# Kernel tuning notes

Hardware: AMD Instinct MI355X
Metric: run time of the kernel (lower is better)

## Reference

```python
"""Hybrid streaming-encoder residual block (Hymba-style parallel head groups).

Input  x: (BATCH, SEQ, D_MODEL) float32.
Output y: (BATCH, SEQ, D_MODEL).

Per layer (Conformer macaron layout, pre-RMSNorm everywhere):
  h = h + 1/2 * SwiGLU_1(RMSNorm(h))
  h = h + W_out[ norm(FoX heads) || norm(gated short-conv channels) ]   (one combined input projection)
  h = h + 1/2 * SwiGLU_2(RMSNorm(h))
  h = RMSNorm(h)
N_META learned meta tokens are prepended before the first layer and dropped at the end.
All mixers are strictly causal per frame (forgetting attention: s <= t; depthwise conv: left-padded),
which implies chunk-causality for chunks of CHUNK frames; meta tokens lead every sequence.
"""
import jax, jax.numpy as jnp
from jax import lax
import numpy as np

D_MODEL = 1024
BATCH = 4
SEQ = 8192
DEPTH = 1

N_META = 16
D_MIX = D_MODEL
D_ATTN = D_MIX // 2
D_CONV = D_MIX - D_ATTN
ATTN_HEADS = 8
HEAD_DIM = D_ATTN // ATTN_HEADS
CONV_WIDTH = 3
D_FF = 2816
Q_BLOCK = 128
EPS = 1e-6
MIX_IN_SIZES = (D_ATTN, D_ATTN, D_ATTN, ATTN_HEADS, D_CONV, D_CONV, D_CONV)
MIX_IN_WIDTH = sum(MIX_IN_SIZES)
MIX_IN_SPLITS = tuple(int(s) for s in np.cumsum(MIX_IN_SIZES)[:-1])


def rmsnorm(x, g):
    xf = x.astype(jnp.float32)
    y = xf * lax.rsqrt(jnp.mean(xf * xf, axis=-1, keepdims=True) + EPS)
    return (y * g.astype(jnp.float32)).astype(x.dtype)


def swiglu(h, w_in, w_out):
    gate, up = jnp.split(h @ w_in, 2, axis=-1)
    return (jax.nn.silu(gate) * up) @ w_out


def forgetting_attention(q, k, v, f_logit, b_forget, q_norm, k_norm):
    """FoX: softmax(q.k/sqrt(d) + F[t] - F[s]) over s <= t, F = cumsum log sigmoid(forget logits).
    q, k, v: (b, l, D_ATTN); f_logit: (b, l, H). Returns (b, l, D_ATTN)."""
    b, l, _ = q.shape
    q = rmsnorm(q.reshape(b, l, ATTN_HEADS, HEAD_DIM), q_norm)
    k = rmsnorm(k.reshape(b, l, ATTN_HEADS, HEAD_DIM), k_norm)
    v = v.reshape(b, l, ATTN_HEADS, HEAD_DIM)
    log_f = jax.nn.log_sigmoid((f_logit + b_forget).astype(jnp.float32))
    cum = jnp.cumsum(log_f, axis=1)
    lp = -(-l // Q_BLOCK) * Q_BLOCK
    pad = lp - l
    nb = lp // Q_BLOCK
    pad4 = ((0, 0), (0, pad), (0, 0), (0, 0))
    qh = jnp.pad(q, pad4).transpose(0, 2, 1, 3).astype(jnp.float32)
    kh = jnp.pad(k, pad4).transpose(0, 2, 1, 3).astype(jnp.float32)
    vh = jnp.pad(v, pad4).transpose(0, 2, 1, 3)
    cum_h = jnp.pad(cum, ((0, 0), (0, pad), (0, 0))).transpose(0, 2, 1)
    q_blocks = qh.reshape(b, ATTN_HEADS, nb, Q_BLOCK, HEAD_DIM).transpose(2, 0, 1, 3, 4)
    cq_blocks = cum_h.reshape(b, ATTN_HEADS, nb, Q_BLOCK).transpose(2, 0, 1, 3)
    kpos = jnp.arange(lp)
    scale = HEAD_DIM ** -0.5

    def one_block(args):
        qb, cqb, blk = args
        s = jnp.einsum('bhqd,bhkd->bhqk', qb, kh) * scale \
            + cqb[..., :, None] - cum_h[..., None, :]
        qpos = blk * Q_BLOCK + jnp.arange(Q_BLOCK)
        s = jnp.where(kpos[None, :] <= qpos[:, None], s, -jnp.inf)
        p = jax.nn.softmax(s, axis=-1)
        return jnp.einsum('bhqk,bhkd->bhqd', p.astype(vh.dtype), vh)

    o = lax.map(one_block, (q_blocks, cq_blocks, jnp.arange(nb)))
    o = o.transpose(1, 0, 3, 2, 4).reshape(b, lp, D_ATTN)[:, :l]
    return o.astype(q.dtype)


def gated_short_conv(gate_b, gate_c, u, conv_w):
    """y = B * causal_depthwise_conv3(C * u); inputs (b, l, D_CONV), conv_w (CONV_WIDTH, D_CONV)."""
    z = gate_c * u
    l = z.shape[1]
    zp = jnp.pad(z, ((0, 0), (CONV_WIDTH - 1, 0), (0, 0)))
    y = sum(zp[:, i:i + l] * conv_w[i] for i in range(CONV_WIDTH))
    return gate_b * y


def token_mixing(h, w_mix_in, b_forget, q_norm, k_norm, conv_w, attn_out_norm, conv_out_norm, w_mix_out):
    proj = h @ w_mix_in
    q, k, v, f_logit, gate_b, gate_c, u = jnp.split(proj, MIX_IN_SPLITS, axis=-1)
    o_attn = forgetting_attention(q, k, v, f_logit, b_forget, q_norm, k_norm)
    o_conv = gated_short_conv(gate_b, gate_c, u, conv_w)
    merged = jnp.concatenate([rmsnorm(o_attn, attn_out_norm), rmsnorm(o_conv, conv_out_norm)], axis=-1)
    return merged @ w_mix_out


def setup_inputs(seed: int = 0) -> dict:
    key = jax.random.key(seed)
    ks = jax.random.split(key, 20)
    f32 = jnp.float32
    nrm = lambda k, shape, s: jax.random.normal(k, shape, f32) * s
    gain = lambda k, shape: 1.0 + 0.02 * jax.random.normal(k, shape, f32)
    L = DEPTH
    return {
        "x": jax.random.normal(ks[0], (BATCH, SEQ, D_MODEL), f32),
        "meta_tokens": nrm(ks[1], (N_META, D_MODEL), 1.0),
        "ffn1_norm": gain(ks[2], (L, D_MODEL)),
        "ffn1_w_in": nrm(ks[3], (L, D_MODEL, 2 * D_FF), D_MODEL ** -0.5),
        "ffn1_w_out": nrm(ks[4], (L, D_FF, D_MODEL), D_FF ** -0.5),
        "mix_norm": gain(ks[5], (L, D_MODEL)),
        "w_mix_in": nrm(ks[6], (L, D_MODEL, MIX_IN_WIDTH), D_MODEL ** -0.5),
        "b_forget": nrm(ks[7], (L, ATTN_HEADS), 0.1),
        "q_norm": gain(ks[8], (L, HEAD_DIM)),
        "k_norm": gain(ks[9], (L, HEAD_DIM)),
        "conv_w": nrm(ks[10], (L, CONV_WIDTH, D_CONV), CONV_WIDTH ** -0.5),
        "attn_out_norm": gain(ks[11], (L, D_ATTN)),
        "conv_out_norm": gain(ks[12], (L, D_CONV)),
        "w_mix_out": nrm(ks[13], (L, D_MIX, D_MODEL), D_MIX ** -0.5),
        "ffn2_norm": gain(ks[14], (L, D_MODEL)),
        "ffn2_w_in": nrm(ks[15], (L, D_MODEL, 2 * D_FF), D_MODEL ** -0.5),
        "ffn2_w_out": nrm(ks[16], (L, D_FF, D_MODEL), D_FF ** -0.5),
        "final_norm": gain(ks[17], (L, D_MODEL)),
    }


def reference(x, meta_tokens, ffn1_norm, ffn1_w_in, ffn1_w_out, mix_norm, w_mix_in, b_forget,
              q_norm, k_norm, conv_w, attn_out_norm, conv_out_norm, w_mix_out,
              ffn2_norm, ffn2_w_in, ffn2_w_out, final_norm):
    b = x.shape[0]
    meta = jnp.broadcast_to(meta_tokens[None].astype(x.dtype), (b, N_META, D_MODEL))
    h = jnp.concatenate([meta, x], axis=1)
    for i in range(DEPTH):
        h = h + 0.5 * swiglu(rmsnorm(h, ffn1_norm[i]), ffn1_w_in[i], ffn1_w_out[i])
        h = h + token_mixing(rmsnorm(h, mix_norm[i]), w_mix_in[i], b_forget[i], q_norm[i], k_norm[i],
                             conv_w[i], attn_out_norm[i], conv_out_norm[i], w_mix_out[i])
        h = h + 0.5 * swiglu(rmsnorm(h, ffn2_norm[i]), ffn2_w_in[i], ffn2_w_out[i])
        h = rmsnorm(h, final_norm[i])
    return h[:, N_META:]
```

## Files before the change

kernel.hip:

```cpp
#include <hip/hip_runtime.h>
#include <hip/hip_cooperative_groups.h>
#include <cstdio>
#include <cstdint>
#include <cmath>
namespace cg = cooperative_groups;
namespace pg8 {
#define PG8_LAS __attribute__((address_space(3)))
typedef unsigned short bf16_t;
typedef short bf16x8 __attribute__((ext_vector_type(8)));
typedef float f32x4 __attribute__((ext_vector_type(4)));
typedef unsigned u32x4 __attribute__((ext_vector_type(4)));
constexpr int BM = 256, BK = 64, HALF = 128, HTB = HALF * BK * 2  , STAGE_BYTES = 8 * HTB, NXCD = 8, WGM = 8;

__host__ __device__ __forceinline__ int lds_byte(int r, int c) { const int st = (r >> 4) * 2 + (c >> 5), rr = r & 15, cc = c & 31, ob = rr * 64 + cc * 2; return st * 1024 + (ob ^ (((ob >> 9) & 1) << 5)); }
__host__ __device__ __forceinline__ void stage_rc(int b, int& R, int& C) { const int st = b / 1024, sb = b % 1024, swz = sb ^ (((sb >> 9) & 1) << 5); R = (st >> 1) * 16 + swz / 64; C = (st & 1) * 32 + (swz % 64) / 2; }
__host__ __device__ __forceinline__ int perm32(int rho) { const int n = rho >> 4, i = rho & 15; return 8 * (i >> 2) + 4 * n + (i & 3); }

struct Unit { int pm, pn; };
struct Gemm { const bf16_t* A; const bf16_t* Bt; int M, N, K; };

struct StaticOrder {
    int nM, nN, nwg, G, c;
    __host__ __device__ void init(int M, int N, int G_, int c_) { nM = M / BM; nN = N / BM; nwg = nM * nN; G = G_; c = c_; }
    __host__ __device__ bool next(int i, Unit& u) const {
        const long L = (long)i * G + c; if (L >= nwg) return false;
        int wgid = (int)L; { const int q = nwg / NXCD, r = nwg % NXCD, xcd = wgid % NXCD, off = wgid / NXCD; wgid = (xcd < r ? xcd * (q + 1) : r * (q + 1) + (xcd - r) * q) + off; }
        const int nig = WGM * nN, gid = wgid / nig, fm = gid * WGM, gsz = (nM - fm) < WGM ? (nM - fm) : WGM;
        u.pm = fm + ((wgid % nig) % gsz); u.pn = (wgid % nig) / gsz; return true;
    }
    __device__ __forceinline__ void a_ready(const Unit&) const {}
    __device__ __forceinline__ void done(const Unit&) const {}
};

__device__ __forceinline__ unsigned cvt_pk_bf16(float lo, float hi) { unsigned r; asm volatile("v_cvt_pk_bf16_f32 %0, %1, %2" : "=v"(r) : "v"(lo), "v"(hi)); return r; }
typedef float f32x2 __attribute__((ext_vector_type(2)));
template <class Epi, class Sched, bool ALIGN_EPI = false, bool SP2 = false>
__device__ __forceinline__ void gemm_phase(PG8_LAS unsigned char* lds, const Gemm g, const Sched& S, const Epi& E) {
    const int tid = threadIdx.x, wid = __builtin_amdgcn_readfirstlane(tid >> 6), lane = tid & 63, wr = wid >> 2, wc = wid & 3, fr = lane & 15, fq = lane >> 4;
    const int K = g.K, nt = K / BK;
    unsigned voffA[2], voffB[2];
#pragma unroll
    for (int i = 0; i < 2; ++i) { int R, C; stage_rc(tid * 16 + i * 8192, R, C); const int Rb = Epi::PERM ? ((R & ~31) + perm32(R & 31)) : R;
        voffA[i] = (unsigned)(R * K + C) * 2u; voffB[i] = (unsigned)(Rb * K + C) * 2u; }
    const size_t kstep = (size_t)(BK * 2);
    const size_t hstep = (size_t)HALF * K * 2;
    const size_t tstep = 2 * hstep;
    const unsigned ldsw = (unsigned)wid * 1024u;
    const int aoff = lds_byte(wr * 64 + fr, fq * 8), boff = lds_byte(wc * 32 + fr, fq * 8);
#define PG8_SA(b, h) (((b) * 2 + (h)) * HTB)
#define PG8_SB(b, h) ((4 + (b) * 2 + (h)) * HTB)
#define PG8_STAGE(bufoff, gbase, voff) do { _Pragma("unroll") for (int _i = 0; _i < 2; ++_i) \
        __builtin_amdgcn_global_load_lds((const unsigned*)((const char*)(gbase) + (voff)[_i]), (PG8_LAS unsigned*)(lds + (bufoff) + ldsw + _i * 8192), 16, 0, 0); } while (0)
#define PG8_LDA(dst, b, h) do { _Pragma("unroll") for (int m = 0; m < 4; ++m) _Pragma("unroll") for (int k = 0; k < 2; ++k) dst[m][k] = *(const PG8_LAS bf16x8*)(lds + PG8_SA(b, h) + aoff + m * 2048 + k * 1024); } while (0)
// ... 208 lines not shown
                for (int m = 0; m < 4; ++m) {
                    const int row = row0 + ai * 128 + m * 16; const float rs = row_rstd(part, row);
                    float a[2][8]; float ss = 0.f;
#pragma unroll
                    for (int bj = 0; bj < 2; ++bj)
#pragma unroll
                        for (int i = 0; i < 8; ++i) { a[bj][i] = acc[ai][bj][m][i >> 2][i & 3] * rs; ss += a[bj][i] * a[bj][i]; }
                    ss += __shfl_xor(ss, 16); ss += __shfl_xor(ss, 32);
                    const float rr = 1.0f / sqrtf(ss * (1.0f / 64.0f) + EPS);
#pragma unroll
                    for (int bj = 0; bj < 2; ++bj) { u32x4 w;
                        w.x = cvtpk(a[bj][0] * rr * g[bj][0], a[bj][1] * rr * g[bj][1]); w.y = cvtpk(a[bj][2] * rr * g[bj][2], a[bj][3] * rr * g[bj][3]);
                        w.z = cvtpk(a[bj][4] * rr * g[bj][4], a[bj][5] * rr * g[bj][5]); w.w = cvtpk(a[bj][6] * rr * g[bj][6], a[bj][7] * rr * g[bj][7]);
                        *(u32x4*)(base + (size_t)row * DH + head * 64 + bj * 32 + 8 * fq) = w; }
                }
        } else if (pn < 8) {
            bf16_t* base = pn < 6 ? V : B; const int col0 = (pn & 1) * 256 + wc * 32 + 8 * fq;
#pragma unroll
            for (int ai = 0; ai < 2; ++ai)
#pragma unroll
                for (int m = 0; m < 4; ++m) {
                    const int row = row0 + ai * 128 + m * 16; const float rs = row_rstd(part, row);
#pragma unroll
                    for (int bj = 0; bj < 2; ++bj) { const f32x4 v0 = acc[ai][bj][m][0] * rs, v1 = acc[ai][bj][m][1] * rs; u32x4 w;
                        w.x = cvtpk(v0[0], v0[1]); w.y = cvtpk(v0[2], v0[3]); w.z = cvtpk(v1[0], v1[1]); w.w = cvtpk(v1[2], v1[3]);
                        *(u32x4*)(base + (size_t)row * DH + col0 + 128 * bj) = w; }
                }
        } else if (pn < 12) {
            const int col0 = (pn - 8) * 128 + wc * 32 + 8 * fq;
#pragma unroll
            for (int ai = 0; ai < 2; ++ai)
#pragma unroll
// ... 125 lines not shown
    else if (item < 32) { const int ch0 = (item - 16) * 32; wr[0] = 2048 + 256 * (ch0 >> 7) + (ch0 & 127); wr[1] = wr[0] + 16; wr[2] = wr[0] + 128; wr[3] = wr[1] + 128; }
    else { wr[0] = 3072; wr[1] = 3072; wr[2] = 3072; wr[3] = 3072; }
    f32x4 acc[4];
    mini16<4, D>(XA + (size_t)M * D, WMI, wr, acc, lds, wave, lane);
    if (wave != 0) return;
    const int tok = lane & 15, nq = lane >> 4; const float rs = meta_rstd(mpart, tok); const size_t row = (size_t)M + tok;
    if (item < 8) { float ss = 0.f;
#pragma unroll
        for (int c = 0; c < 4; ++c) { acc[c] = acc[c] * rs; ss += (acc[c][0] * acc[c][0] + acc[c][1] * acc[c][1]) + (acc[c][2] * acc[c][2] + acc[c][3] * acc[c][3]); }
        ss += __shfl_xor(ss, 16); ss += __shfl_xor(ss, 32); const float rr = 1.0f / sqrtf(ss * (1.0f / 64.0f) + EPS);
#pragma unroll
        for (int c = 0; c < 4; ++c) { const f32x4 g = *(const f32x4*)(kn + 16 * c + 4 * nq); const f32x4 v = acc[c] * rr * g; u32x2 w; w.x = cvtpk(v[0], v[1]); w.y = cvtpk(v[2], v[3]);
            *(u32x2*)(K + row * DH + item * 64 + 16 * c + 4 * nq) = w; } }
    else if (item < 16) {
#pragma unroll
        for (int c = 0; c < 4; ++c) { const f32x4 v = acc[c] * rs; u32x2 w; w.x = cvtpk(v[0], v[1]); w.y = cvtpk(v[2], v[3]); *(u32x2*)(V + row * DH + (item - 8) * 64 + 16 * c + 4 * nq) = w; } }
    else if (item < 32) { const float r2 = rs * rs;
#pragma unroll
        for (int c = 0; c < 2; ++c) { const f32x4 v = acc[c] * acc[2 + c] * r2; u32x2 w; w.x = cvtpk(v[0], v[1]); w.y = cvtpk(v[2], v[3]); *(u32x2*)(Z + row * DH + (item - 16) * 32 + 16 * c + 4 * nq) = w; } }
    else if (nq < 2) {
#pragma unroll
        for (int i = 0; i < 4; ++i) { const int h = 4 * nq + i; logfT[(size_t)h * MP + row] = log_sigmoid(acc[0][i] * rs + bfg[h]); } }
}
__device__ __forceinline__ void flog_wg(const bf16_t* XA, const bf16_t* WMI, float* logfT, const float* part1, const float* bfg, int rowbase, LAS unsigned char* lds, int wave, int lane) {
    const int r = lane & 15, q = lane >> 4;
    const bf16_t* wp = WMI + (size_t)(3072 + r) * D + wave * 128 + 8 * q;
    bf16x8 wv[4];
#pragma unroll
    for (int s = 0; s < 4; ++s) wv[s] = *(const bf16x8*)(wp + 32 * s);
    LAS f32x4* P = (LAS f32x4*)lds;
#pragma unroll
    for (int g = 0; g < 8; ++g) { const bf16_t* xp = XA + (size_t)(rowbase + 16 * g + r) * D + wave * 128 + 8 * q; f32x4 acc = (f32x4){0.f, 0.f, 0.f, 0.f};
#pragma unroll
        for (int s = 0; s < 4; ++s) acc = __builtin_amdgcn_mfma_f32_16x16x32_bf16(wv[s], *(const bf16x8*)(xp + 32 * s), acc, 0, 0, 0);
        P[(wave * 8 + g) * 64 + lane] = acc; }
    __syncthreads();
    f32x4 s = P[wave * 64 + lane];
#pragma unroll
    for (int w = 1; w < 8; ++w) s += P[(w * 8 + wave) * 64 + lane];
    const int tok = lane & 15, nq = lane >> 4, row = rowbase + 16 * wave + tok; const float rs = row_rstd(part1, row);
    if (nq < 2) {
#pragma unroll
        for (int i = 0; i < 4; ++i) { const int h = 4 * nq + i; logfT[(size_t)h * MP + row] = log_sigmoid(s[i] * rs + bfg[h]); } }
    __syncthreads();
}

struct MixP { const bf16_t *Q, *K, *V, *B, *Z; const float* logfT; const float* cw; bf16_t* out; float thresh; };

__device__ __forceinline__ void mixer_unit(const MixP& p, int b, int t0, LAS unsigned char* lds, int wave, int lane) {
    const int r32 = lane & 31, hi = lane >> 5, h = wave;
    LAS float* sc = (LAS float*)lds + wave * 64;
    LAS float* ssq = (LAS float*)(lds + 4096);
    const size_t rowq = (size_t)b * SEQ + t0;
    bf16x8 qf[4];
    { const bf16_t* qp = p.Q + (rowq + r32) * DH + h * 64 + 8 * hi;
#pragma unroll
      for (int ks = 0; ks < 4; ++ks) qf[ks] = *(const bf16x8*)(qp + 16 * ks); }
    float mrun = -INFINITY, l = 0.f; f32x16 o0, o1;
#pragma unroll
    for (int r = 0; r < 16; ++r) { o0[r] = 0.f; o1[r] = 0.f; }
    const int jd = t0 >> 6, T0 = jd << 6;
    float base = 0.f;
    for (int j = jd; j >= -1; --j) {
        if (j < jd && base < -p.thresh) break;
        const int nvalid = j >= 0 ? 64 : 16;
        const size_t krow0 = j >= 0 ? (size_t)b * SEQ + 64 * j : (size_t)M;
        const float Lv = lane < nvalid ? p.logfT[(size_t)h * MP + krow0 + lane] * LOG2E : 0.f;
        float P = Lv;
#pragma unroll
        for (int o = 1; o < 64; o <<= 1) { const float t = __shfl_up(P, o); if (lane >= o) P += t; }
        const float tot = __int_as_float(__builtin_amdgcn_readlane(__float_as_int(P), 63));
        const float p31 = __int_as_float(__builtin_amdgcn_readlane(__float_as_int(P), 31));
        const float bj = (j == jd) ? ((t0 > T0) ? p31 : 0.f) : base + tot;
        sc[lane] = bj - P; base = bj;
        f32x16 s0, s1;
#pragma unroll
        for (int r = 0; r < 16; ++r) { s0[r] = 0.f; s1[r] = 0.f; }
        { const bf16_t* kp = p.K + (krow0 + r32) * DH + h * 64 + 8 * hi;
#pragma unroll
          for (int ks = 0; ks < 4; ++ks) { const bf16x8 k0 = *(const bf16x8*)(kp + 16 * ks), k1 = *(const bf16x8*)(kp + 32 * DH + 16 * ks);
              s0 = __builtin_amdgcn_mfma_f32_32x32x16_bf16(k0, qf[ks], s0, 0, 0, 0); s1 = __builtin_amdgcn_mfma_f32_32x32x16_bf16(k1, qf[ks], s1, 0, 0, 0); } }
        asm volatile("s_waitcnt lgkmcnt(0)" ::: "memory");
#pragma unroll
        for (int g = 0; g < 4; ++g) { const f32x4 b0 = *(const LAS f32x4*)(sc + 8 * g + 4 * hi), b1 = *(const LAS f32x4*)(sc + 32 + 8 * g + 4 * hi);
#pragma unroll
            for (int i = 0; i < 4; ++i) { s0[4 * g + i] += b0[i]; s1[4 * g + i] += b1[i]; } }
        if (j == jd) { const int qa = t0 + r32 - T0;
#pragma unroll
            for (int r = 0; r < 16; ++r) { const int key = (r & 3) + 8 * (r >> 2) + 4 * hi; if (key > qa) s0[r] = -INFINITY; if (key + 32 > qa) s1[r] = -INFINITY; } }
        if (j < 0) {
#pragma unroll
            for (int r = 0; r < 16; ++r) { const int key = (r & 3) + 8 * (r >> 2) + 4 * hi; if (key >= 16) s0[r] = -INFINITY; s1[r] = -INFINITY; } }
        float mt = fmaxf(s0[0], s1[0]);
#pragma unroll
        for (int r = 1; r < 16; ++r) mt = fmaxf(mt, fmaxf(s0[r], s1[r]));
        mt = fmaxf(mt, __shfl_xor(mt, 32));
        const float mn = fmaxf(mrun, mt), al = __builtin_amdgcn_exp2f(mrun - mn); mrun = mn;
        float ps = 0.f;
#pragma unroll
        for (int r = 0; r < 16; ++r) { s0[r] = __builtin_amdgcn_exp2f(s0[r] - mn); s1[r] = __builtin_amdgcn_exp2f(s1[r] - mn); ps += s0[r] + s1[r]; }
        l = l * al + ps;
#pragma unroll
        for (int r = 0; r < 16; ++r) { o0[r] *= al; o1[r] *= al; }
#pragma unroll
        for (int g4 = 0; g4 < 4; ++g4) {
            if (j < 0 && g4 > 0) break;
            const int sub = g4 & 1; u32x4 pw;
            if (g4 < 2) { pw.x = cvtpk(s0[8 * sub + 0], s0[8 * sub + 1]); pw.y = cvtpk(s0[8 * sub + 2], s0[8 * sub + 3]); pw.z = cvtpk(s0[8 * sub + 4], s0[8 * sub + 5]); pw.w = cvtpk(s0[8 * sub + 6], s0[8 * sub + 7]); }
            else        { pw.x = cvtpk(s1[8 * sub + 0], s1[8 * sub + 1]); pw.y = cvtpk(s1[8 * sub + 2], s1[8 * sub + 3]); pw.z = cvtpk(s1[8 * sub + 4], s1[8 * sub + 5]); pw.w = cvtpk(s1[8 * sub + 6], s1[8 * sub + 7]); }
            const bf16x8 pf = __builtin_bit_cast(bf16x8, pw);
            const bf16_t* vp = p.V + (krow0 + 16 * g4 + 4 * hi) * DH + h * 64 + r32;
            bf16x8 v0, v1;
#pragma unroll
            for (int i = 0; i < 4; ++i) { v0[i] = (short)vp[i * DH]; v0[4 + i] = (short)vp[(8 + i) * DH]; v1[i] = (short)vp[i * DH + 32]; v1[4 + i] = (short)vp[(8 + i) * DH + 32]; }
            o0 = __builtin_amdgcn_mfma_f32_32x32x16_bf16(v0, pf, o0, 0, 0, 0); o1 = __builtin_amdgcn_mfma_f32_32x32x16_bf16(v1, pf, o1, 0, 0, 0);
        }
    }
    l += __shfl_xor(l, 32);
    const float inv = 1.0f / l; float ss = 0.f;
#pragma unroll
    for (int r = 0; r < 16; ++r) { o0[r] *= inv; o1[r] *= inv; ss += o0[r] * o0[r] + o1[r] * o1[r]; }
    ss += __shfl_xor(ss, 32);
    if (hi == 0) ssq[r32 * 8 + h] = ss;
    { const int c0 = lane * 8;
      float w0[8], w1[8], w2[8];
#pragma unroll
      for (int i = 0; i < 8; ++i) { w0[i] = p.cw[c0 + i]; w1[i] = p.cw[DH + c0 + i]; w2[i] = p.cw[2 * DH + c0 + i]; }
#pragma unroll 1
      for (int rr = 0; rr < 4; ++rr) { const int t = t0 + wave + 8 * rr; const size_t row = (size_t)b * SEQ + t;
          const size_t row1 = t >= 1 ? row - 1 : (size_t)M + 15, row2 = t >= 2 ? row - 2 : (size_t)M + 14 + t;
          const u32x4 z0 = *(const u32x4*)(p.Z + row * DH + c0), z1 = *(const u32x4*)(p.Z + row1 * DH + c0), z2 = *(const u32x4*)(p.Z + row2 * DH + c0), bv = *(const u32x4*)(p.B + row * DH + c0);
          float y[8]; float s2 = 0.f;
#pragma unroll
          for (int i = 0; i < 4; ++i) {
              y[2 * i] = bf_lo(bv[i]) * (w0[2 * i] * bf_lo(z2[i]) + w1[2 * i] * bf_lo(z1[i]) + w2[2 * i] * bf_lo(z0[i]));
              y[2 * i + 1] = bf_hi(bv[i]) * (w0[2 * i + 1] * bf_hi(z2[i]) + w1[2 * i + 1] * bf_hi(z1[i]) + w2[2 * i + 1] * bf_hi(z0[i]));
              s2 += y[2 * i] * y[2 * i] + y[2 * i + 1] * y[2 * i + 1]; }
          s2 = wave_sum(s2); const float rs = 1.0f / sqrtf(s2 * (1.0f / 512.0f) + EPS);
          u32x4 w; w.x = cvtpk(y[0] * rs, y[1] * rs); w.y = cvtpk(y[2] * rs, y[3] * rs); w.z = cvtpk(y[4] * rs, y[5] * rs); w.w = cvtpk(y[6] * rs, y[7] * rs);
          *(u32x4*)(p.out + row * D + DH + c0) = w; } }
    __syncthreads();
    { const f32x4 a = *(const LAS f32x4*)(ssq + r32 * 8), c = *(const LAS f32x4*)(ssq + r32 * 8 + 4);
      const float tot = ((a[0] + a[1]) + (a[2] + a[3])) + ((c[0] + c[1]) + (c[2] + c[3]));
      const float rs = 1.0f / sqrtf(tot * (1.0f / 512.0f) + EPS);
      bf16_t* op = p.out + (rowq + r32) * D + h * 64 + 4 * hi;
#pragma unroll
      for (int g = 0; g < 4; ++g) { u32x2 w;
          w.x = cvtpk(o0[4 * g] * rs, o0[4 * g + 1] * rs); w.y = cvtpk(o0[4 * g + 2] * rs, o0[4 * g + 3] * rs); *(u32x2*)(op + 8 * g) = w;
          w.x = cvtpk(o1[4 * g] * rs, o1[4 * g + 1] * rs); w.y = cvtpk(o1[4 * g + 2] * rs, o1[4 * g + 3] * rs); *(u32x2*)(op + 32 + 8 * g) = w; } }
    __syncthreads();
}
// ... 7 lines not shown
#define XB_TOPGEN   3392
#define XCD_BAR_WORDS 3456
#define XB_SPIN_CAP (1u << 18)

__device__ __forceinline__ unsigned xb_ld(unsigned* p)              { return __hip_atomic_load(p, __ATOMIC_RELAXED, __HIP_MEMORY_SCOPE_AGENT); }
__device__ __forceinline__ unsigned xb_add(unsigned* p, unsigned v) { return __hip_atomic_fetch_add(p, v, __ATOMIC_RELAXED, __HIP_MEMORY_SCOPE_AGENT); }
__device__ __forceinline__ unsigned xb_xcc_id() { return (unsigned)__builtin_amdgcn_s_getreg((3 << 11) | 20) & 0xFu; }
#define XB_SPIN(cond, bar) do { unsigned _sp = 0; while (cond) { __builtin_amdgcn_s_sleep(1); \
    if ((++_sp & 255u) == 0u) { if (xb_ld(&(bar)[XB_TMO])) break; if (_sp > XB_SPIN_CAP) { atomicAdd(&(bar)[XB_TMO], 1u); break; } } } } while (0)

struct XcdBarrier {
    unsigned* bar; unsigned x;
    volatile LAS unsigned* st;
};

__device__ __forceinline__ XcdBarrier xcd_barrier_post(unsigned* bar, volatile LAS unsigned* st) {
    XcdBarrier b; b.bar = bar; b.x = xb_xcc_id(); b.st = st;
    if (threadIdx.x == 0) (void)xb_add(&bar[XB_XCNT(b.x)], 1u);
    return b;
}
__device__ __forceinline__ void xcd_barrier_complete(unsigned* bar, unsigned x, unsigned& nloc, unsigned& nx) {
    const unsigned G = gridDim.x * gridDim.y * gridDim.z;
    unsigned sum, cnt, mine, sp = 0u;
    for (;;) {
        sum = 0u; cnt = 0u; mine = 0u;
#pragma unroll
        for (unsigned j = 0; j < 16; ++j) { const unsigned c = xb_ld(&bar[XB_XCNT(j)]); sum += c; cnt += (c > 0u) ? 1u : 0u; mine = (j == x) ? c : mine; }
        if (sum == G) break;
        __builtin_amdgcn_s_sleep(1);
        if ((++sp & 255u) == 0u) { if (xb_ld(&bar[XB_TMO])) break; if (sp > XB_SPIN_CAP) { atomicAdd(&bar[XB_TMO], 1u); break; } }
    }
    nloc = mine > 0u ? mine : 1u; nx = cnt > 0u ? cnt : 1u;
}

__device__ __forceinline__ void xcd_barrier(const XcdBarrier& b) {
    asm volatile("s_waitcnt vmcnt(0)" ::: "memory");
    __syncthreads();
    if (threadIdx.x == 0) {
        unsigned* bar = b.bar;
        __builtin_amdgcn_s_waitcnt(0);
        unsigned nloc = b.st[0], nx = b.st[1];
        if (nloc == 0u) { xcd_barrier_complete(bar, b.x, nloc, nx); b.st[0] = nloc; b.st[1] = nx; }
        const unsigned old = xb_add(&bar[XB_XSUB(b.x)], 1u);
        const unsigned gen = old / nloc;
        if (old + 1u == (gen + 1u) * nloc) {
            __builtin_amdgcn_fence(__ATOMIC_RELEASE, "agent");
            asm volatile("s_waitcnt vmcnt(0)" ::: "memory");
            const unsigned og = xb_add(&bar[XB_TOP], 1u);
            const unsigned tg = og / nx;
            if (og + 1u == (tg + 1u) * nx) xb_add(&bar[XB_TOPGEN], 1u);
            else XB_SPIN(xb_ld(&bar[XB_TOPGEN]) == tg, bar);
            __builtin_amdgcn_fence(__ATOMIC_ACQUIRE, "agent");
            xb_add(&bar[XB_XGEN(b.x)], 1u);
            asm volatile("s_waitcnt vmcnt(0)" ::: "memory");
        } else {
            XB_SPIN(xb_ld(&bar[XB_XGEN(b.x)]) == gen, bar);
            __builtin_amdgcn_fence(__ATOMIC_ACQUIRE, "agent");
            asm volatile("s_waitcnt vmcnt(0)" ::: "memory");
        }
    }
    __syncthreads();
}

__global__ void __launch_bounds__(NWAVES * 64, 2) fwd_mega(Args a) {
    extern __shared__ __attribute__((aligned(16))) unsigned char lds_raw[];
    LAS unsigned char* lds = (LAS unsigned char*)lds_raw;
    cg::grid_group grid = cg::this_grid();
    const int tid = threadIdx.x, lane = tid & 63, wave = __builtin_amdgcn_readfirstlane(tid >> 6);
    const int G = gridDim.x, bx = blockIdx.x;
    const int vcu = (G % 8 == 0) ? (bx % 8) * (G / 8) + bx / 8 : bx;
    const int gw = vcu * NWAVES + wave, NGW = G * NWAVES;
    unsigned char* ws = a.ws;
    bf16_t *W1 = (bf16_t*)(ws + WS_W1), *W1O = (bf16_t*)(ws + WS_W1O), *WMI = (bf16_t*)(ws + WS_WMI), *WMO = (bf16_t*)(ws + WS_WMO), *W2 = (bf16_t*)(ws + WS_W2), *W2O = (bf16_t*)(ws + WS_W2O);
    bf16_t *XA = (bf16_t*)(ws + WS_XA), *XB = (bf16_t*)(ws + WS_XB), *ACT = (bf16_t*)(ws + WS_ACT);
    bf16_t *Qb = ACT, *Kb = (bf16_t*)(ws + WS_ACT + QKV_STRIDE), *Vb = (bf16_t*)(ws + WS_ACT + 2 * QKV_STRIDE), *Bb = (bf16_t*)(ws + WS_ACT + 3 * QKV_STRIDE), *Zb = (bf16_t*)(ws + WS_ACT + 4 * QKV_STRIDE);
    float *part0 = (float*)(ws + WS_PART), *part1 = (float*)(ws + WS_PART + PART_STRIDE), *part2 = (float*)(ws + WS_PART + 2 * PART_STRIDE), *part3 = (float*)(ws + WS_PART + 3 * PART_STRIDE);
    float *logfT = (float*)(ws + WS_LOGF), *mpart = (float*)(ws + WS_RESM);

    volatile LAS unsigned* bst = (volatile LAS unsigned*)(lds + 131072 + 64);
    if (tid < 2) bst[tid] = 0u;
    unsigned* barw = (unsigned*)(ws + WS_CTL);
    if (bx == 0) for (int i = tid; i < XCD_BAR_WORDS; i += NWAVES * 64) __hip_atomic_store(barw + i, 0u, __ATOMIC_RELAXED, __HIP_MEMORY_SCOPE_AGENT);
    __syncthreads();
    p0_prologue(a, lds, gw, NGW, wave, lane);
    grid.sync();
    const XcdBarrier bar = xcd_barrier_post(barw, bst);
    if (vcu < 176) meta_up(XA, W1, ACT, part0, vcu, lds, wave, lane);
    { pg8::Gemm g{XA, W1, M, 2 * DFF, D}; pg8::StaticOrder S; S.init(M, 2 * DFF, G, bx); EpiSwiGLU E{ACT, part0};
      pg8::gemm_phase<EpiSwiGLU, pg8::StaticOrder, true, true>(lds, g, S, E); }
    xcd_barrier(bar);
    if (vcu < 64) meta_down(ACT, W1O, a.in[I_META], XA, mpart, vcu, lds, wave, lane);
    { pg8::Gemm g{ACT, W1O, M, D, DFF}; pg8::StaticOrder S; S.init(M, D, G, bx); EpiResid<false> E{XA, nullptr, XA, part1, 0.5f};
      pg8::gemm_phase<EpiResid<false>, pg8::StaticOrder, true, true>(lds, g, S, E); }
    xcd_barrier(bar);
    if (vcu < 33) meta_mix(XA, WMI, Kb, Vb, Zb, logfT, mpart, a.in[I_KN], a.in[I_BF], vcu, lds, wave, lane);
    for (int it = vcu; it < M / 128; it += G) flog_wg(XA, WMI, logfT, part1, a.in[I_BF], it * 128, lds, wave, lane);
    { pg8::Gemm g{XA, WMI, M, 3072, D}; pg8::StaticOrder S; S.init(M, 3072, G, bx); EpiMixIn E{Qb, Kb, Vb, Bb, Zb, logfT, part1, a.in[I_QN], a.in[I_KN], a.in[I_BF]};
      pg8::gemm_phase<EpiMixIn, pg8::StaticOrder, true, true>(lds, g, S, E); }
    xcd_barrier(bar);
    { float gq = fabsf(a.in[I_QN][lane]), gk = fabsf(a.in[I_KN][lane]);
#pragma unroll
      for (int o = 1; o < 64; o <<= 1) { gq = fmaxf(gq, __shfl_xor(gq, o)); gk = fmaxf(gk, __shfl_xor(gk, o)); }
      MixP mp{Qb, Kb, Vb, Bb, Zb, logfT, a.in[I_CW], XB, 2.0f * (8.0f * gq * gk * LOG2E * 1.05f) + 170.0f};
      constexpr int NU = M / 32;
      for (int u = vcu; u < NU; u += G) { const int b = u / (SEQ / 32), t0 = (u % (SEQ / 32)) * 32; mixer_unit(mp, b, t0, lds, wave, lane); } }
    xcd_barrier(bar);
    { pg8::Gemm g{XB, WMO, M, D, D}; pg8::StaticOrder S; S.init(M, D, G, bx); EpiResid<false> E{XA, nullptr, XA, part2, 1.0f};
      pg8::gemm_phase<EpiResid<false>, pg8::StaticOrder, true, true>(lds, g, S, E); }
    xcd_barrier(bar);
    { pg8::Gemm g{XA, W2, M, 2 * DFF, D}; pg8::StaticOrder S; S.init(M, 2 * DFF, G, bx); EpiSwiGLU E{ACT, part2};
      pg8::gemm_phase<EpiSwiGLU, pg8::StaticOrder, true, true>(lds, g, S, E); }
    xcd_barrier(bar);
    { pg8::Gemm g{ACT, W2O, M, D, DFF}; pg8::StaticOrder S; S.init(M, D, G, bx); EpiResid<false> E{XA, nullptr, XA, part3, 0.5f};
      pg8::gemm_phase<EpiResid<false>, pg8::StaticOrder, true, true>(lds, g, S, E); }
    xcd_barrier(bar);
    { const float* gfn = a.in[I_FN]; f32x4 gv[4];
#pragma unroll
      for (int j = 0; j < 4; ++j) gv[j] = ((const f32x4*)gfn)[lane + 64 * j];
      for (int row = gw; row < M; row += NGW) { const float rs = row_rstd(part3, row); f32x4* rp = (f32x4*)(a.out + (size_t)row * D); const u32x2* hp = (const u32x2*)(XA + (size_t)row * D);
#pragma unroll
          for (int j = 0; j < 4; ++j) { const u32x2 hv = hp[lane + 64 * j]; const f32x4 v = (f32x4){bf_lo(hv.x), bf_hi(hv.x), bf_lo(hv.y), bf_hi(hv.y)}; rp[lane + 64 * j] = v * rs * gv[j]; } } }
}

extern "C" void kernel_launch(void* const* d_in, const int* in_sizes, int n_in, void* d_out, int out_size, void* d_ws, size_t ws_size, hipStream_t stream) {
    static int grid = 0;
    if (grid == 0) {
        if (n_in != 18 || in_sizes[0] != M * D || out_size != M * D || ws_size < WS_END) { fprintf(stderr, "kernel_launch: unexpected shapes (n_in %d, in0 %d, out %d, ws %zu < %zu)\n", n_in, n_in > 0 ? in_sizes[0] : -1, out_size, ws_size, (size_t)WS_END); grid = -1; return; }
        int dev = 0, cus = 0, per_cu = 0;
        if (hipGetDevice(&dev) != hipSuccess || hipDeviceGetAttribute(&cus, hipDeviceAttributeMultiprocessorCount, dev) != hipSuccess) { grid = -1; return; }
        if (hipFuncSetAttribute((const void*)fwd_mega, hipFuncAttributeMaxDynamicSharedMemorySize, LDS_BYTES) != hipSuccess) { fprintf(stderr, "kernel_launch: hipFuncSetAttribute failed\n"); grid = -1; return; }
        if (hipOccupancyMaxActiveBlocksPerMultiprocessor(&per_cu, (const void*)fwd_mega, NWAVES * 64, LDS_BYTES) != hipSuccess || per_cu < 1) { fprintf(stderr, "kernel_launch: occupancy query gave %d\n", per_cu); (void)hipGetLastError(); grid = -1; return; }
// ... 11 lines not shown
```

Before: 1.554 ms.

## Store V transposed, prefetch K/logf, DPP scan, and stage V via LDS in mixer

The mix-in GEMM epilogue and the meta path now write V in a per-head transposed layout (channel-major over time). This lets the attention mixer load V with wide vector loads and stage it through LDS, replacing the previous scattered 2-byte gathers. The mixer also prefetches the next block's K and log-forget values one iteration ahead, replaces the shfl_up prefix scan with a DPP scan, and hoists the conv-branch global loads out of their loop. Lane and thread IDs are recomputed via mbcnt to reduce register pressure. The transposed V epilogue uses strided 2-byte global stores, which may be costly.

```diff
diff --git a/kernel.hip b/kernel.hip
--- a/kernel.hip
+++ b/kernel.hip
@@ -35,8 +35,9 @@
 __device__ __forceinline__ unsigned cvt_pk_bf16(float lo, float hi) { unsigned r; asm volatile("v_cvt_pk_bf16_f32 %0, %1, %2" : "=v"(r) : "v"(lo), "v"(hi)); return r; }
 typedef float f32x2 __attribute__((ext_vector_type(2)));
 template <class Epi, class Sched, bool ALIGN_EPI = false, bool SP2 = false>
-__device__ __forceinline__ void gemm_phase(PG8_LAS unsigned char* lds, const Gemm g, const Sched& S, const Epi& E) {
-    const int tid = threadIdx.x, wid = __builtin_amdgcn_readfirstlane(tid >> 6), lane = tid & 63, wr = wid >> 2, wc = wid & 3, fr = lane & 15, fq = lane >> 4;
+__device__ __forceinline__ void gemm_phase(PG8_LAS unsigned char* lds, const Gemm g, const Sched& S, const Epi& E, const int wid) {
+    int z_ = 0; asm volatile("" : "+v"(z_)); const int lane_ = __builtin_amdgcn_mbcnt_hi(~0u, __builtin_amdgcn_mbcnt_lo(~0u, z_));
+    const int lane = lane_, tid = wid * 64 + lane, wr = wid >> 2, wc = wid & 3, fr = lane & 15, fq = lane >> 4;
     const int K = g.K, nt = K / BK;
     unsigned voffA[2], voffB[2];
 #pragma unroll
@@ -275,8 +276,22 @@
                         w.z = cvtpk(a[bj][4] * rr * g[bj][4], a[bj][5] * rr * g[bj][5]); w.w = cvtpk(a[bj][6] * rr * g[bj][6], a[bj][7] * rr * g[bj][7]);
                         *(u32x4*)(base + (size_t)row * DH + head * 64 + bj * 32 + 8 * fq) = w; }
                 }
+        } else if (pn < 6) {
+            const int col0 = (pn & 1) * 256 + wc * 32 + 8 * fq;
+#pragma unroll
+            for (int ai = 0; ai < 2; ++ai)
+#pragma unroll
+                for (int m = 0; m < 4; ++m) {
+                    const int row = row0 + ai * 128 + m * 16; const float rs = row_rstd(part, row); const int bb = row / SEQ, t = row % SEQ;
+#pragma unroll
+                    for (int bj = 0; bj < 2; ++bj) { const int c = col0 + 128 * bj; bf16_t* vp = V + ((size_t)(bb * NH) * 64 + c) * SEQ + t;
+                        const f32x4 v0 = acc[ai][bj][m][0] * rs, v1 = acc[ai][bj][m][1] * rs;
+                        const unsigned w0 = cvtpk(v0[0], v0[1]), w1 = cvtpk(v0[2], v0[3]), w2 = cvtpk(v1[0], v1[1]), w3 = cvtpk(v1[2], v1[3]);
+                        vp[0] = (bf16_t)w0; vp[SEQ] = (bf16_t)(w0 >> 16); vp[2 * SEQ] = (bf16_t)w1; vp[3 * SEQ] = (bf16_t)(w1 >> 16);
+                        vp[4 * SEQ] = (bf16_t)w2; vp[5 * SEQ] = (bf16_t)(w2 >> 16); vp[6 * SEQ] = (bf16_t)w3; vp[7 * SEQ] = (bf16_t)(w3 >> 16); }
+                }
         } else if (pn < 8) {
-            bf16_t* base = pn < 6 ? V : B; const int col0 = (pn & 1) * 256 + wc * 32 + 8 * fq;
+            bf16_t* base = B; const int col0 = (pn & 1) * 256 + wc * 32 + 8 * fq;
 #pragma unroll
             for (int ai = 0; ai < 2; ++ai)
 #pragma unroll
@@ -432,7 +447,8 @@
             *(u32x2*)(K + row * DH + item * 64 + 16 * c + 4 * nq) = w; } }
     else if (item < 16) {
 #pragma unroll
-        for (int c = 0; c < 4; ++c) { const f32x4 v = acc[c] * rs; u32x2 w; w.x = cvtpk(v[0], v[1]); w.y = cvtpk(v[2], v[3]); *(u32x2*)(V + row * DH + (item - 8) * 64 + 16 * c + 4 * nq) = w; } }
+        for (int c = 0; c < 4; ++c) { const f32x4 v = acc[c] * rs; const unsigned w0 = cvtpk(v[0], v[1]), w1 = cvtpk(v[2], v[3]); bf16_t* vp = V + (size_t)((item - 8) * 64 + 16 * c + 4 * nq) * 16 + tok;
+            vp[0] = (bf16_t)w0; vp[16] = (bf16_t)(w0 >> 16); vp[32] = (bf16_t)w1; vp[48] = (bf16_t)(w1 >> 16); } }
     else if (item < 32) { const float r2 = rs * rs;
 #pragma unroll
         for (int c = 0; c < 2; ++c) { const f32x4 v = acc[c] * acc[2 + c] * r2; u32x2 w; w.x = cvtpk(v[0], v[1]); w.y = cvtpk(v[2], v[3]); *(u32x2*)(Z + row * DH + (item - 16) * 32 + 16 * c + 4 * nq) = w; } }
@@ -463,11 +479,18 @@
     __syncthreads();
 }
 
-struct MixP { const bf16_t *Q, *K, *V, *B, *Z; const float* logfT; const float* cw; bf16_t* out; float thresh; };
-
+struct MixP { const bf16_t *Q, *K, *VT, *VTm, *B, *Z; const float* logfT; const float* cw; bf16_t* out; float thresh; };
+
+__device__ __forceinline__ float wave_scan_incl(float v) {
+#define DPP_ADD(ctrl, rmask) v += __int_as_float(__builtin_amdgcn_update_dpp(0, __float_as_int(v), ctrl, rmask, 0xf, false))
+    DPP_ADD(0x111, 0xf); DPP_ADD(0x112, 0xf); DPP_ADD(0x114, 0xf); DPP_ADD(0x118, 0xf);
+    DPP_ADD(0x142, 0xa);
+    DPP_ADD(0x143, 0xc);
+#undef DPP_ADD
+    return v;
+}
 __device__ __forceinline__ void mixer_unit(const MixP& p, int b, int t0, LAS unsigned char* lds, int wave, int lane) {
     const int r32 = lane & 31, hi = lane >> 5, h = wave;
-    LAS float* sc = (LAS float*)lds + wave * 64;
     LAS float* ssq = (LAS float*)(lds + 4096);
     const size_t rowq = (size_t)b * SEQ + t0;
     bf16x8 qf[4];
@@ -478,15 +501,31 @@
 #pragma unroll
     for (int r = 0; r < 16; ++r) { o0[r] = 0.f; o1[r] = 0.f; }
     const int jd = t0 >> 6, T0 = jd << 6;
+    const char* Kh = (const char*)(p.K + h * 64);
+    const char* Vh = (const char*)(p.VT + (size_t)(b * NH + h) * 64 * SEQ);
+    const char* Vm = (const char*)(p.VTm + (size_t)h * 64 * 16);
+    const char* Lh = (const char*)(p.logfT + (size_t)h * MP);
+#define KROW(j_) ((j_) >= 0 ? (size_t)b * SEQ + 64 * (j_) : (size_t)M)
+    bf16x8 kc[8]; float Lc;
+    { const char* kp = Kh + KROW(jd) * DH * 2; const unsigned koff0 = (unsigned)(r32 * DH + 8 * hi) * 2u;
+#pragma unroll
+      for (int ks = 0; ks < 4; ++ks) { kc[2 * ks] = *(const bf16x8*)(kp + koff0 + 32 * ks); kc[2 * ks + 1] = *(const bf16x8*)(kp + koff0 + 32 * DH * 2 + 32 * ks); }
+      Lc = *(const float*)(Lh + KROW(jd) * 4 + (unsigned)lane * 4u); }
     float base = 0.f;
-    for (int j = jd; j >= -1; --j) {
-        if (j < jd && base < -p.thresh) break;
+    for (int j = jd; ; --j) {
+        int ln = lane; asm volatile("" : "+v"(ln));
+        const int r32 = ln & 31, hi = ln >> 5, lane = ln;
+        const unsigned koff = (unsigned)(r32 * DH + 8 * hi) * 2u, vldoff = (unsigned)((lane >> 3) * SEQ + 8 * (lane & 7)) * 2u, voffm = (unsigned)(r32 * 16 + 4 * hi) * 2u, loffx = (unsigned)lane * 4u, loffm = (unsigned)(lane & 15) * 4u;
+        LAS float* sc = (LAS float*)lds + wave * 64; LAS unsigned char* vt = lds + 8192 + wave * 8704;
+        u32x4 vld[8];
+        if (j >= 0) { const char* vp = Vh + (size_t)(64 * j) * 2;
+#pragma unroll
+            for (int i = 0; i < 8; ++i) vld[i] = *(const u32x4*)(vp + vldoff + (size_t)(8 * i) * SEQ * 2); }
+        else {
+#pragma unroll
+            for (int i = 0; i < 2; ++i) { const u32x2 a_ = *(const u32x2*)(Vm + voffm + i * 32 * 16 * 2), b_ = *(const u32x2*)(Vm + voffm + i * 32 * 16 * 2 + 16); vld[i] = (u32x4){a_.x, a_.y, b_.x, b_.y}; } }
         const int nvalid = j >= 0 ? 64 : 16;
-        const size_t krow0 = j >= 0 ? (size_t)b * SEQ + 64 * j : (size_t)M;
-        const float Lv = lane < nvalid ? p.logfT[(size_t)h * MP + krow0 + lane] * LOG2E : 0.f;
-        float P = Lv;
-#pragma unroll
-        for (int o = 1; o < 64; o <<= 1) { const float t = __shfl_up(P, o); if (lane >= o) P += t; }
+        const float P = wave_scan_incl(lane < nvalid ? Lc * LOG2E : 0.f);
         const float tot = __int_as_float(__builtin_amdgcn_readlane(__float_as_int(P), 63));
         const float p31 = __int_as_float(__builtin_amdgcn_readlane(__float_as_int(P), 31));
         const float bj = (j == jd) ? ((t0 > T0) ? p31 : 0.f) : base + tot;
@@ -494,21 +533,23 @@
         f32x16 s0, s1;
 #pragma unroll
         for (int r = 0; r < 16; ++r) { s0[r] = 0.f; s1[r] = 0.f; }
-        { const bf16_t* kp = p.K + (krow0 + r32) * DH + h * 64 + 8 * hi;
-#pragma unroll
-          for (int ks = 0; ks < 4; ++ks) { const bf16x8 k0 = *(const bf16x8*)(kp + 16 * ks), k1 = *(const bf16x8*)(kp + 32 * DH + 16 * ks);
-              s0 = __builtin_amdgcn_mfma_f32_32x32x16_bf16(k0, qf[ks], s0, 0, 0, 0); s1 = __builtin_amdgcn_mfma_f32_32x32x16_bf16(k1, qf[ks], s1, 0, 0, 0); } }
+#pragma unroll
+        for (int ks = 0; ks < 4; ++ks) { s0 = __builtin_amdgcn_mfma_f32_32x32x16_bf16(kc[2 * ks], qf[ks], s0, 0, 0, 0); s1 = __builtin_amdgcn_mfma_f32_32x32x16_bf16(kc[2 * ks + 1], qf[ks], s1, 0, 0, 0); }
+        if (j >= 0) { const char* kp = Kh + KROW(j - 1) * DH * 2;
+#pragma unroll
+            for (int ks = 0; ks < 4; ++ks) { kc[2 * ks] = *(const bf16x8*)(kp + koff + 32 * ks); kc[2 * ks + 1] = *(const bf16x8*)(kp + koff + 32 * DH * 2 + 32 * ks); }
+            Lc = *(const float*)(Lh + KROW(j - 1) * 4 + (j > 0 ? loffx : loffm)); }
         asm volatile("s_waitcnt lgkmcnt(0)" ::: "memory");
 #pragma unroll
         for (int g = 0; g < 4; ++g) { const f32x4 b0 = *(const LAS f32x4*)(sc + 8 * g + 4 * hi), b1 = *(const LAS f32x4*)(sc + 32 + 8 * g + 4 * hi);
 #pragma unroll
             for (int i = 0; i < 4; ++i) { s0[4 * g + i] += b0[i]; s1[4 * g + i] += b1[i]; } }
-        if (j == jd) { const int qa = t0 + r32 - T0;
-#pragma unroll
-            for (int r = 0; r < 16; ++r) { const int key = (r & 3) + 8 * (r >> 2) + 4 * hi; if (key > qa) s0[r] = -INFINITY; if (key + 32 > qa) s1[r] = -INFINITY; } }
-        if (j < 0) {
-#pragma unroll
-            for (int r = 0; r < 16; ++r) { const int key = (r & 3) + 8 * (r >> 2) + 4 * hi; if (key >= 16) s0[r] = -INFINITY; s1[r] = -INFINITY; } }
+        if (j == jd) { const int qa4 = t0 + r32 - T0 - 4 * hi;
+#pragma unroll
+            for (int r = 0; r < 16; ++r) { if ((r & 3) + 8 * (r >> 2) > qa4) s0[r] = -INFINITY; if ((r & 3) + 8 * (r >> 2) + 32 > qa4) s1[r] = -INFINITY; } }
+        if (j < 0) { const int h4 = 4 * hi;
+#pragma unroll
+            for (int r = 0; r < 16; ++r) { if ((r & 3) + 8 * (r >> 2) >= 16 - h4) s0[r] = -INFINITY; s1[r] = -INFINITY; } }
         float mt = fmaxf(s0[0], s1[0]);
 #pragma unroll
         for (int r = 1; r < 16; ++r) mt = fmaxf(mt, fmaxf(s0[r], s1[r]));
@@ -520,19 +561,29 @@
         l = l * al + ps;
 #pragma unroll
         for (int r = 0; r < 16; ++r) { o0[r] *= al; o1[r] *= al; }
-#pragma unroll
-        for (int g4 = 0; g4 < 4; ++g4) {
-            if (j < 0 && g4 > 0) break;
-            const int sub = g4 & 1; u32x4 pw;
-            if (g4 < 2) { pw.x = cvtpk(s0[8 * sub + 0], s0[8 * sub + 1]); pw.y = cvtpk(s0[8 * sub + 2], s0[8 * sub + 3]); pw.z = cvtpk(s0[8 * sub + 4], s0[8 * sub + 5]); pw.w = cvtpk(s0[8 * sub + 6], s0[8 * sub + 7]); }
-            else        { pw.x = cvtpk(s1[8 * sub + 0], s1[8 * sub + 1]); pw.y = cvtpk(s1[8 * sub + 2], s1[8 * sub + 3]); pw.z = cvtpk(s1[8 * sub + 4], s1[8 * sub + 5]); pw.w = cvtpk(s1[8 * sub + 6], s1[8 * sub + 7]); }
-            const bf16x8 pf = __builtin_bit_cast(bf16x8, pw);
-            const bf16_t* vp = p.V + (krow0 + 16 * g4 + 4 * hi) * DH + h * 64 + r32;
-            bf16x8 v0, v1;
-#pragma unroll
-            for (int i = 0; i < 4; ++i) { v0[i] = (short)vp[i * DH]; v0[4 + i] = (short)vp[(8 + i) * DH]; v1[i] = (short)vp[i * DH + 32]; v1[4 + i] = (short)vp[(8 + i) * DH + 32]; }
-            o0 = __builtin_amdgcn_mfma_f32_32x32x16_bf16(v0, pf, o0, 0, 0, 0); o1 = __builtin_amdgcn_mfma_f32_32x32x16_bf16(v1, pf, o1, 0, 0, 0);
+#define PWPK(S_, o_) (u32x4){cvtpk(S_[o_ + 0], S_[o_ + 1]), cvtpk(S_[o_ + 2], S_[o_ + 3]), cvtpk(S_[o_ + 4], S_[o_ + 5]), cvtpk(S_[o_ + 6], S_[o_ + 7])}
+        if (j >= 0) {
+#pragma unroll
+            for (int i = 0; i < 8; ++i) { LAS unsigned char* wp_ = vt + (8 * i + (lane >> 3)) * 136 + 16 * (lane & 7);
+                *(LAS u32x2*)wp_ = (u32x2){vld[i].x, vld[i].y}; *(LAS u32x2*)(wp_ + 8) = (u32x2){vld[i].z, vld[i].w}; }
+            asm volatile("s_waitcnt lgkmcnt(0)" ::: "memory");
+            const LAS unsigned char* rp_ = vt + r32 * 136 + 8 * hi;
+#pragma unroll
+            for (int g4 = 0; g4 < 4; ++g4) {
+                const u32x4 pw = (g4 < 2) ? PWPK(s0, 8 * (g4 & 1)) : PWPK(s1, 8 * (g4 & 1));
+                const bf16x8 pf = __builtin_bit_cast(bf16x8, pw);
+                const u32x2 a0 = *(const LAS u32x2*)(rp_ + 32 * g4), b0 = *(const LAS u32x2*)(rp_ + 32 * g4 + 16), a1 = *(const LAS u32x2*)(rp_ + 32 * 136 + 32 * g4), b1 = *(const LAS u32x2*)(rp_ + 32 * 136 + 32 * g4 + 16);
+                const u32x4 x0 = (u32x4){a0.x, a0.y, b0.x, b0.y}, x1 = (u32x4){a1.x, a1.y, b1.x, b1.y};
+                o0 = __builtin_amdgcn_mfma_f32_32x32x16_bf16(__builtin_bit_cast(bf16x8, x0), pf, o0, 0, 0, 0);
+                o1 = __builtin_amdgcn_mfma_f32_32x32x16_bf16(__builtin_bit_cast(bf16x8, x1), pf, o1, 0, 0, 0);
+            }
+        } else {
+            const u32x4 pw = PWPK(s0, 0); const bf16x8 pf = __builtin_bit_cast(bf16x8, pw);
+            o0 = __builtin_amdgcn_mfma_f32_32x32x16_bf16(__builtin_bit_cast(bf16x8, vld[0]), pf, o0, 0, 0, 0);
+            o1 = __builtin_amdgcn_mfma_f32_32x32x16_bf16(__builtin_bit_cast(bf16x8, vld[1]), pf, o1, 0, 0, 0);
         }
+#undef PWPK
+        if (j < 0 || base < -p.thresh) break;
     }
     l += __shfl_xor(l, 32);
     const float inv = 1.0f / l; float ss = 0.f;
@@ -540,19 +591,22 @@
     for (int r = 0; r < 16; ++r) { o0[r] *= inv; o1[r] *= inv; ss += o0[r] * o0[r] + o1[r] * o1[r]; }
     ss += __shfl_xor(ss, 32);
     if (hi == 0) ssq[r32 * 8 + h] = ss;
-    { const int c0 = lane * 8;
+    { int c0 = lane * 8; asm volatile("" : "+v"(c0));
       float w0[8], w1[8], w2[8];
 #pragma unroll
       for (int i = 0; i < 8; ++i) { w0[i] = p.cw[c0 + i]; w1[i] = p.cw[DH + c0 + i]; w2[i] = p.cw[2 * DH + c0 + i]; }
-#pragma unroll 1
+      u32x4 z0[4], z1[4], z2[4], bv[4];
+#pragma unroll
       for (int rr = 0; rr < 4; ++rr) { const int t = t0 + wave + 8 * rr; const size_t row = (size_t)b * SEQ + t;
           const size_t row1 = t >= 1 ? row - 1 : (size_t)M + 15, row2 = t >= 2 ? row - 2 : (size_t)M + 14 + t;
-          const u32x4 z0 = *(const u32x4*)(p.Z + row * DH + c0), z1 = *(const u32x4*)(p.Z + row1 * DH + c0), z2 = *(const u32x4*)(p.Z + row2 * DH + c0), bv = *(const u32x4*)(p.B + row * DH + c0);
+          z0[rr] = *(const u32x4*)(p.Z + row * DH + c0); z1[rr] = *(const u32x4*)(p.Z + row1 * DH + c0); z2[rr] = *(const u32x4*)(p.Z + row2 * DH + c0); bv[rr] = *(const u32x4*)(p.B + row * DH + c0); }
+#pragma unroll
+      for (int rr = 0; rr < 4; ++rr) { const size_t row = (size_t)b * SEQ + t0 + wave + 8 * rr;
           float y[8]; float s2 = 0.f;
 #pragma unroll
           for (int i = 0; i < 4; ++i) {
-              y[2 * i] = bf_lo(bv[i]) * (w0[2 * i] * bf_lo(z2[i]) + w1[2 * i] * bf_lo(z1[i]) + w2[2 * i] * bf_lo(z0[i]));
-              y[2 * i + 1] = bf_hi(bv[i]) * (w0[2 * i + 1] * bf_hi(z2[i]) + w1[2 * i + 1] * bf_hi(z1[i]) + w2[2 * i + 1] * bf_hi(z0[i]));
+              y[2 * i] = bf_lo(bv[rr][i]) * (w0[2 * i] * bf_lo(z2[rr][i]) + w1[2 * i] * bf_lo(z1[rr][i]) + w2[2 * i] * bf_lo(z0[rr][i]));
+              y[2 * i + 1] = bf_hi(bv[rr][i]) * (w0[2 * i + 1] * bf_hi(z2[rr][i]) + w1[2 * i + 1] * bf_hi(z1[rr][i]) + w2[2 * i + 1] * bf_hi(z0[rr][i]));
               s2 += y[2 * i] * y[2 * i] + y[2 * i + 1] * y[2 * i + 1]; }
           s2 = wave_sum(s2); const float rs = 1.0f / sqrtf(s2 * (1.0f / 512.0f) + EPS);
           u32x4 w; w.x = cvtpk(y[0] * rs, y[1] * rs); w.y = cvtpk(y[2] * rs, y[3] * rs); w.z = cvtpk(y[4] * rs, y[5] * rs); w.w = cvtpk(y[6] * rs, y[7] * rs);
@@ -590,9 +644,9 @@
     volatile LAS unsigned* st;
 };
 
-__device__ __forceinline__ XcdBarrier xcd_barrier_post(unsigned* bar, volatile LAS unsigned* st) {
+__device__ __forceinline__ XcdBarrier xcd_barrier_post(unsigned* bar, volatile LAS unsigned* st, const bool t0) {
     XcdBarrier b; b.bar = bar; b.x = xb_xcc_id(); b.st = st;
-    if (threadIdx.x == 0) (void)xb_add(&bar[XB_XCNT(b.x)], 1u);
+    if (t0) (void)xb_add(&bar[XB_XCNT(b.x)], 1u);
     return b;
 }
 __device__ __forceinline__ void xcd_barrier_complete(unsigned* bar, unsigned x, unsigned& nloc, unsigned& nx) {
@@ -609,10 +663,10 @@
     nloc = mine > 0u ? mine : 1u; nx = cnt > 0u ? cnt : 1u;
 }
 
-__device__ __forceinline__ void xcd_barrier(const XcdBarrier& b) {
+__device__ __forceinline__ void xcd_barrier(const XcdBarrier& b, const bool t0) {
     asm volatile("s_waitcnt vmcnt(0)" ::: "memory");
     __syncthreads();
-    if (threadIdx.x == 0) {
+    if (t0) {
         unsigned* bar = b.bar;
         __builtin_amdgcn_s_waitcnt(0);
         unsigned nloc = b.st[0], nx = b.st[1];
@@ -642,7 +696,9 @@
     extern __shared__ __attribute__((aligned(16))) unsigned char lds_raw[];
     LAS unsigned char* lds = (LAS unsigned char*)lds_raw;
     cg::grid_group grid = cg::this_grid();
-    const int tid = threadIdx.x, lane = tid & 63, wave = __builtin_amdgcn_readfirstlane(tid >> 6);
+    const int wave = __builtin_amdgcn_readfirstlane((int)threadIdx.x >> 6);
+#define LANE() ({ int z_ = 0; asm volatile("" : "+v"(z_)); (int)__builtin_amdgcn_mbcnt_hi(~0u, __builtin_amdgcn_mbcnt_lo(~0u, z_)); })
+#define TID0() (wave == 0 && LANE() == 0)
     const int G = gridDim.x, bx = blockIdx.x;
     const int vcu = (G % 8 == 0) ? (bx % 8) * (G / 8) + bx / 8 : bx;
     const int gw = vcu * NWAVES + wave, NGW = G * NWAVES;
@@ -652,45 +708,47 @@
     bf16_t *Qb = ACT, *Kb = (bf16_t*)(ws + WS_ACT + QKV_STRIDE), *Vb = (bf16_t*)(ws + WS_ACT + 2 * QKV_STRIDE), *Bb = (bf16_t*)(ws + WS_ACT + 3 * QKV_STRIDE), *Zb = (bf16_t*)(ws + WS_ACT + 4 * QKV_STRIDE);
     float *part0 = (float*)(ws + WS_PART), *part1 = (float*)(ws + WS_PART + PART_STRIDE), *part2 = (float*)(ws + WS_PART + 2 * PART_STRIDE), *part3 = (float*)(ws + WS_PART + 3 * PART_STRIDE);
     float *logfT = (float*)(ws + WS_LOGF), *mpart = (float*)(ws + WS_RESM);
+    bf16_t* VTm = (bf16_t*)(ws + WS_RESM + 65536);
 
     volatile LAS unsigned* bst = (volatile LAS unsigned*)(lds + 131072 + 64);
-    if (tid < 2) bst[tid] = 0u;
     unsigned* barw = (unsigned*)(ws + WS_CTL);
-    if (bx == 0) for (int i = tid; i < XCD_BAR_WORDS; i += NWAVES * 64) __hip_atomic_store(barw + i, 0u, __ATOMIC_RELAXED, __HIP_MEMORY_SCOPE_AGENT);
-    __syncthreads();
-    p0_prologue(a, lds, gw, NGW, wave, lane);
+    { const int tid = wave * 64 + LANE(); if (tid < 2) bst[tid] = 0u;
+      if (bx == 0) for (int i = tid; i < XCD_BAR_WORDS; i += NWAVES * 64) __hip_atomic_store(barw + i, 0u, __ATOMIC_RELAXED, __HIP_MEMORY_SCOPE_AGENT); }
+    __syncthreads();
+    p0_prologue(a, lds, gw, NGW, wave, LANE());
     grid.sync();
-    const XcdBarrier bar = xcd_barrier_post(barw, bst);
-    if (vcu < 176) meta_up(XA, W1, ACT, part0, vcu, lds, wave, lane);
+    const XcdBarrier bar = xcd_barrier_post(barw, bst, TID0());
+#define GBAR() do { XcdBarrier b_ = bar; asm volatile("" : "+s"(b_.bar)); xcd_barrier(b_, TID0()); } while (0)
+    if (vcu < 176) meta_up(XA, W1, ACT, part0, vcu, lds, wave, LANE());
     { pg8::Gemm g{XA, W1, M, 2 * DFF, D}; pg8::StaticOrder S; S.init(M, 2 * DFF, G, bx); EpiSwiGLU E{ACT, part0};
-      pg8::gemm_phase<EpiSwiGLU, pg8::StaticOrder, true, true>(lds, g, S, E); }
-    xcd_barrier(bar);
-    if (vcu < 64) meta_down(ACT, W1O, a.in[I_META], XA, mpart, vcu, lds, wave, lane);
+      pg8::gemm_phase<EpiSwiGLU, pg8::StaticOrder, true, true>(lds, g, S, E, wave); }
+    GBAR();
+    if (vcu < 64) meta_down(ACT, W1O, a.in[I_META], XA, mpart, vcu, lds, wave, LANE());
     { pg8::Gemm g{ACT, W1O, M, D, DFF}; pg8::StaticOrder S; S.init(M, D, G, bx); EpiResid<false> E{XA, nullptr, XA, part1, 0.5f};
-      pg8::gemm_phase<EpiResid<false>, pg8::StaticOrder, true, true>(lds, g, S, E); }
-    xcd_barrier(bar);
-    if (vcu < 33) meta_mix(XA, WMI, Kb, Vb, Zb, logfT, mpart, a.in[I_KN], a.in[I_BF], vcu, lds, wave, lane);
-    for (int it = vcu; it < M / 128; it += G) flog_wg(XA, WMI, logfT, part1, a.in[I_BF], it * 128, lds, wave, lane);
+      pg8::gemm_phase<EpiResid<false>, pg8::StaticOrder, true, true>(lds, g, S, E, wave); }
+    GBAR();
+    if (vcu < 33) meta_mix(XA, WMI, Kb, VTm, Zb, logfT, mpart, a.in[I_KN], a.in[I_BF], vcu, lds, wave, LANE());
+    { const int ln = LANE(); for (int it = vcu; it < M / 128; it += G) flog_wg(XA, WMI, logfT, part1, a.in[I_BF], it * 128, lds, wave, ln); }
     { pg8::Gemm g{XA, WMI, M, 3072, D}; pg8::StaticOrder S; S.init(M, 3072, G, bx); EpiMixIn E{Qb, Kb, Vb, Bb, Zb, logfT, part1, a.in[I_QN], a.in[I_KN], a.in[I_BF]};
-      pg8::gemm_phase<EpiMixIn, pg8::StaticOrder, true, true>(lds, g, S, E); }
-    xcd_barrier(bar);
-    { float gq = fabsf(a.in[I_QN][lane]), gk = fabsf(a.in[I_KN][lane]);
+      pg8::gemm_phase<EpiMixIn, pg8::StaticOrder, true, true>(lds, g, S, E, wave); }
+    GBAR();
+    { const int lane4 = LANE(); float gq = fabsf(a.in[I_QN][lane4]), gk = fabsf(a.in[I_KN][lane4]);
 #pragma unroll
       for (int o = 1; o < 64; o <<= 1) { gq = fmaxf(gq, __shfl_xor(gq, o)); gk = fmaxf(gk, __shfl_xor(gk, o)); }
-      MixP mp{Qb, Kb, Vb, Bb, Zb, logfT, a.in[I_CW], XB, 2.0f * (8.0f * gq * gk * LOG2E * 1.05f) + 170.0f};
+      MixP mp{Qb, Kb, Vb, VTm, Bb, Zb, logfT, a.in[I_CW], XB, 2.0f * (8.0f * gq * gk * LOG2E * 1.05f) + 170.0f};
       constexpr int NU = M / 32;
-      for (int u = vcu; u < NU; u += G) { const int b = u / (SEQ / 32), t0 = (u % (SEQ / 32)) * 32; mixer_unit(mp, b, t0, lds, wave, lane); } }
-    xcd_barrier(bar);
+      for (int u = vcu; u < NU; u += G) { const int b = u / (SEQ / 32), t0 = (u % (SEQ / 32)) * 32; mixer_unit(mp, b, t0, lds, wave, lane4); } }
+    GBAR();
     { pg8::Gemm g{XB, WMO, M, D, D}; pg8::StaticOrder S; S.init(M, D, G, bx); EpiResid<false> E{XA, nullptr, XA, part2, 1.0f};
-      pg8::gemm_phase<EpiResid<false>, pg8::StaticOrder, true, true>(lds, g, S, E); }
-    xcd_barrier(bar);
+      pg8::gemm_phase<EpiResid<false>, pg8::StaticOrder, true, true>(lds, g, S, E, wave); }
+    GBAR();
     { pg8::Gemm g{XA, W2, M, 2 * DFF, D}; pg8::StaticOrder S; S.init(M, 2 * DFF, G, bx); EpiSwiGLU E{ACT, part2};
-      pg8::gemm_phase<EpiSwiGLU, pg8::StaticOrder, true, true>(lds, g, S, E); }
-    xcd_barrier(bar);
+      pg8::gemm_phase<EpiSwiGLU, pg8::StaticOrder, true, true>(lds, g, S, E, wave); }
+    GBAR();
     { pg8::Gemm g{ACT, W2O, M, D, DFF}; pg8::StaticOrder S; S.init(M, D, G, bx); EpiResid<false> E{XA, nullptr, XA, part3, 0.5f};
-      pg8::gemm_phase<EpiResid<false>, pg8::StaticOrder, true, true>(lds, g, S, E); }
-    xcd_barrier(bar);
-    { const float* gfn = a.in[I_FN]; f32x4 gv[4];
+      pg8::gemm_phase<EpiResid<false>, pg8::StaticOrder, true, true>(lds, g, S, E, wave); }
+    GBAR();
+    { const int lane = LANE(); const float* gfn = a.in[I_FN]; f32x4 gv[4];
 #pragma unroll
       for (int j = 0; j < 4; ++j) gv[j] = ((const f32x4*)gfn)[lane + 64 * j];
       for (int row = gw; row < M; row += NGW) { const float rs = row_rstd(part3, row); f32x4* rp = (f32x4*)(a.out + (size_t)row * D); const u32x2* hp = (const u32x2*)(XA + (size_t)row * D);
```

Measured after the change: 1.530 ms. No clear change (-1.5%).
